# Kernel tuning notes

Measured on AMD Instinct MI355X. Metric: run time of the kernel, lower is better.

## Reference

```python
import jax, jax.numpy as jnp
from jax import lax

D_MODEL = 2048
BATCH = 4
SEQ = 2048
DEPTH = 2

CTX_LEN = 256
GRID_W = 64
MLA_HEADS = 6
MLA_Q_RANK = 512
MLA_KV_RANK = 512
MLA_NOPE = 128
MLA_ROPE = 64
MLA_V = 128
MLA_QK = MLA_NOPE + MLA_ROPE
MLA_OUT = MLA_HEADS * MLA_V
CONV_DIM = 512
CONV_WIDTH = 3
NA_HEADS = 6
NA_HEAD_DIM = 128
NA_DIM = NA_HEADS * NA_HEAD_DIM
NA_WIN_R = 8
NA_WIN_C = 16
MIX_DIM = MLA_OUT + CONV_DIM + NA_DIM
OFF_MLA_Q = 0
OFF_MLA_KV = OFF_MLA_Q + MLA_Q_RANK
OFF_CONV_B = OFF_MLA_KV + MLA_KV_RANK + MLA_ROPE
OFF_CONV_C = OFF_CONV_B + CONV_DIM
OFF_CONV_H = OFF_CONV_C + CONV_DIM
OFF_NA_Q = OFF_CONV_H + CONV_DIM
OFF_NA_K = OFF_NA_Q + NA_DIM
OFF_NA_V = OFF_NA_K + NA_DIM
IN_DIM = OFF_NA_V + NA_DIM
D_FF = -(-8 * D_MODEL // (3 * 256)) * 256
ROPE_THETA = 10000.0
LN_EPS = 1e-6
RMS_EPS = 1e-6
Q_BLOCK = 128
ADA_SCALE = 0.5
DEEPNORM_ALPHA = (2 * DEPTH) ** 0.25
DEEPNORM_BETA = (8 * DEPTH) ** -0.25


def layer_norm(x, g, b):
    xf = x.astype(jnp.float32)
    mu = jnp.mean(xf, axis=-1, keepdims=True)
    var = jnp.mean(jnp.square(xf - mu), axis=-1, keepdims=True)
    return ((xf - mu) * lax.rsqrt(var + LN_EPS) * g + b).astype(x.dtype)


def rms_norm(x, g):
    xf = x.astype(jnp.float32)
    return (xf * lax.rsqrt(jnp.mean(xf * xf, axis=-1, keepdims=True) + RMS_EPS) * g).astype(x.dtype)


def modulate(x, shift, scale):
    return x * (1 + scale) + shift


def heads(z, lo, n_heads, d):
    return z[..., lo:lo + n_heads * d].reshape(*z.shape[:-1], n_heads, d)


def axial_rope_tables(n_tokens, dtype):
    t = jnp.arange(n_tokens)
    row = (t // GRID_W).astype(jnp.float32)
    col = (t % GRID_W).astype(jnp.float32)
    n_freq = MLA_ROPE // 4
    inv = ROPE_THETA ** (-jnp.arange(n_freq, dtype=jnp.float32) / n_freq)
    ar = row[:, None] * inv
    ac = col[:, None] * inv
    ang = jnp.concatenate([ar, ar, ac, ac], axis=-1)
    return jnp.cos(ang).astype(dtype), jnp.sin(ang).astype(dtype)


def apply_axial_rope(x, cos, sin):
    a1, a2, b1, b2 = jnp.split(x, 4, axis=-1)
    rot = jnp.concatenate([-a2, a1, -b2, b1], axis=-1)
    return x * cos + rot * sin


def full_attention(q, k, v):
    scale = q.shape[-1] ** -0.5
    s = jnp.einsum('bqhd,bkhd->bhqk', q, k).astype(jnp.float32) * scale
    p = jax.nn.softmax(s, axis=-1).astype(v.dtype)
    return jnp.einsum('bhqk,bkhd->bqhd', p, v)


def blocked_attention(q, k, v):
    B, S, H, d = q.shape
    nb = S // Q_BLOCK
    qb = jnp.moveaxis(q.reshape(B, nb, Q_BLOCK, H, d), 1, 0)
    o = lax.map(lambda qi: full_attention(qi, k, v), qb)
    return jnp.moveaxis(o, 0, 1).reshape(B, S, H, v.shape[-1])


def mla_queries(z, g_q, w_qb):
    cq = rms_norm(z[..., OFF_MLA_Q:OFF_MLA_Q + MLA_Q_RANK], g_q)
    q = (cq @ w_qb).reshape(*z.shape[:-1], MLA_HEADS, MLA_QK)
    return q[..., :MLA_NOPE], q[..., MLA_NOPE:]


def mla_kv(z, g_kv, w_kvb):
    ckv = rms_norm(z[..., OFF_MLA_KV:OFF_MLA_KV + MLA_KV_RANK], g_kv)
    k_rope = z[..., OFF_MLA_KV + MLA_KV_RANK:OFF_CONV_B]
    kv = (ckv @ w_kvb).reshape(*z.shape[:-1], MLA_HEADS, MLA_NOPE + MLA_V)
    return kv[..., :MLA_NOPE], k_rope, kv[..., MLA_NOPE:]


def mla_keys(k_nope, k_rope):
    kr = jnp.broadcast_to(k_rope[..., None, :], k_nope.shape[:-1] + (MLA_ROPE,))
    return jnp.concatenate([k_nope, kr], axis=-1)


def gated_short_conv(z, w):
    gb = z[..., OFF_CONV_B:OFF_CONV_C]
    gc = z[..., OFF_CONV_C:OFF_CONV_H]
    h = z[..., OFF_CONV_H:OFF_NA_Q]
    u = jnp.pad(gc * h, ((0, 0), (1, 1), (0, 0)))
    y = u[:, :-2] * w[0] + u[:, 1:-1] * w[1] + u[:, 2:] * w[2]
    return gb * y


def neighbourhood_attention(q, k, v, k_ctx, v_ctx, rpb):
    B, S, H, d = q.shape
    rows = S // GRID_W
    kr = min(NA_WIN_R, rows)
    scale = d ** -0.5
    qg = q.reshape(B, rows, GRID_W, H, d)
    kg = k.reshape(B, rows, GRID_W, H, d)
    vg = v.reshape(B, rows, GRID_W, H, d)
    r = jnp.arange(rows)
    r0 = jnp.clip(r - kr // 2, 0, rows - kr)
    row_idx = r0[:, None] + jnp.arange(kr)[None, :]
    k_band = kg[:, row_idx]
    v_band = vg[:, row_idx]
    col = jnp.arange(GRID_W)
    c0 = jnp.clip(col - NA_WIN_C // 2, 0, GRID_W - NA_WIN_C)
    in_win = (col[None, :] >= c0[:, None]) & (col[None, :] < c0[:, None] + NA_WIN_C)
    dr = row_idx - r[:, None] + NA_WIN_R - 1
    dc = jnp.clip(col[None, :] - col[:, None], 1 - NA_WIN_C, NA_WIN_C - 1) + NA_WIN_C - 1
    bias = rpb[:, dr[:, None, :, None], dc[None, :, None, :]]
    s_loc = jnp.einsum('brqhd,brikhd->bhrqik', qg, k_band).astype(jnp.float32) * scale + bias.astype(jnp.float32)
    s_loc = jnp.where(in_win[:, None, :], s_loc, -jnp.inf)
    s_ctx = jnp.einsum('brqhd,bmhd->bhrqm', qg, k_ctx).astype(jnp.float32) * scale
    s = jnp.concatenate([s_loc.reshape(B, H, rows, GRID_W, kr * GRID_W), s_ctx], axis=-1)
    p = jax.nn.softmax(s, axis=-1).astype(v.dtype)
    p_loc = p[..., :kr * GRID_W].reshape(B, H, rows, GRID_W, kr, GRID_W)
    p_ctx = p[..., kr * GRID_W:]
    o = (jnp.einsum('bhrqik,brikhd->brqhd', p_loc, v_band)
         + jnp.einsum('bhrqm,bmhd->brqhd', p_ctx, v_ctx))
    return o.reshape(B, S, H, d)


def swiglu(x, w_gate, w_up, w_down):
    return (jax.nn.silu(x @ w_gate) * (x @ w_up)) @ w_down


def setup_inputs(seed: int = 0) -> dict:
    key = jax.random.key(seed)
    ks = jax.random.split(key, 24)
    L = DEPTH

    def nrm(k, shape, s):
        return jax.random.normal(k, shape, jnp.float32) * s

    return {
        'x': nrm(ks[0], (BATCH, SEQ, D_MODEL), 1.0),
        'c': nrm(ks[1], (BATCH, D_MODEL), 1.0),
        'ctx': nrm(ks[2], (BATCH, CTX_LEN, D_MODEL), 1.0),
        'c_ctx': nrm(ks[3], (D_MODEL,), 1.0),
        'ada_w': nrm(ks[4], (L, D_MODEL, 6 * D_MODEL), ADA_SCALE * D_MODEL ** -0.5),
        'ada_b': nrm(ks[5], (L, 6 * D_MODEL), 0.02),
        'w_in': nrm(ks[6], (L, D_MODEL, IN_DIM), D_MODEL ** -0.5),
        'mla_q_norm': 1.0 + nrm(ks[7], (L, MLA_Q_RANK), 0.02),
        'mla_wq_b': nrm(ks[8], (L, MLA_Q_RANK, MLA_HEADS * MLA_QK), MLA_Q_RANK ** -0.5),
        'mla_kv_norm': 1.0 + nrm(ks[9], (L, MLA_KV_RANK), 0.02),
        'mla_wkv_b': nrm(ks[10], (L, MLA_KV_RANK, MLA_HEADS * (MLA_NOPE + MLA_V)), MLA_KV_RANK ** -0.5),
        'conv_w': nrm(ks[11], (L, CONV_WIDTH, CONV_DIM), CONV_WIDTH ** -0.5),
        'na_rpb': nrm(ks[12], (L, NA_HEADS, 2 * NA_WIN_R - 1, 2 * NA_WIN_C - 1), 0.1),
        'w_out': nrm(ks[13], (L, MIX_DIM, D_MODEL), DEEPNORM_BETA * MIX_DIM ** -0.5),
        'ln1_g': 1.0 + nrm(ks[14], (L, D_MODEL), 0.02),
        'ln1_b': nrm(ks[15], (L, D_MODEL), 0.02),
        'ffn_w_gate': nrm(ks[16], (L, D_MODEL, D_FF), D_MODEL ** -0.5),
        'ffn_w_up': nrm(ks[17], (L, D_MODEL, D_FF), D_MODEL ** -0.5),
        'ffn_w_down': nrm(ks[18], (L, D_FF, D_MODEL), DEEPNORM_BETA * D_FF ** -0.5),
        'ln2_g': 1.0 + nrm(ks[19], (L, D_MODEL), 0.02),
        'ln2_b': nrm(ks[20], (L, D_MODEL), 0.02),
    }


def reference(x, c, ctx, c_ctx, ada_w, ada_b, w_in, mla_q_norm, mla_wq_b, mla_kv_norm, mla_wkv_b,
              conv_w, na_rpb, w_out, ln1_g, ln1_b, ffn_w_gate, ffn_w_up, ffn_w_down, ln2_g, ln2_b):
    B, S, _ = x.shape
    cos, sin = axial_rope_tables(S, x.dtype)
    h_ctx = ctx
    for l in range(DEPTH):
        last = l == DEPTH - 1
        sh1, sc1, g1, sh2, sc2, g2 = jnp.split(jax.nn.silu(c) @ ada_w[l] + ada_b[l], 6, axis=-1)
        csh1, csc1, cg1, csh2, csc2, cg2 = jnp.split(jax.nn.silu(c_ctx) @ ada_w[l] + ada_b[l], 6, axis=-1)

        z_lat = modulate(x, sh1[:, None], sc1[:, None]) @ w_in[l]
        z_ctx = modulate(h_ctx, csh1, csc1) @ w_in[l]

        qn, qr = mla_queries(z_lat, mla_q_norm[l], mla_wq_b[l])
        kn, kr, v = mla_kv(z_lat, mla_kv_norm[l], mla_wkv_b[l])
        q_lat = jnp.concatenate([qn, apply_axial_rope(qr, cos[:, None, :], sin[:, None, :])], axis=-1)
        k_lat = mla_keys(kn, apply_axial_rope(kr, cos, sin))
        ckn, ckr, cv = mla_kv(z_ctx, mla_kv_norm[l], mla_wkv_b[l])
        k_ctx = mla_keys(ckn, ckr)
        a_lat = blocked_attention(q_lat, jnp.concatenate([k_ctx, k_lat], axis=1),
                                  jnp.concatenate([cv, v], axis=1))

        conv_lat = gated_short_conv(z_lat, conv_w[l])

        nq = heads(z_lat, OFF_NA_Q, NA_HEADS, NA_HEAD_DIM)
        nk = heads(z_lat, OFF_NA_K, NA_HEADS, NA_HEAD_DIM)
        nv = heads(z_lat, OFF_NA_V, NA_HEADS, NA_HEAD_DIM)
        cnk = heads(z_ctx, OFF_NA_K, NA_HEADS, NA_HEAD_DIM)
        cnv = heads(z_ctx, OFF_NA_V, NA_HEADS, NA_HEAD_DIM)
        n_lat = neighbourhood_attention(nq, nk, nv, cnk, cnv, na_rpb[l])

        mix = jnp.concatenate([a_lat.reshape(B, S, MLA_OUT), conv_lat, n_lat.reshape(B, S, NA_DIM)], axis=-1)
        x_new = layer_norm(DEEPNORM_ALPHA * x + g1[:, None] * (mix @ w_out[l]), ln1_g[l], ln1_b[l])
        ffn = swiglu(modulate(x_new, sh2[:, None], sc2[:, None]), ffn_w_gate[l], ffn_w_up[l], ffn_w_down[l])
        x_new = layer_norm(DEEPNORM_ALPHA * x_new + g2[:, None] * ffn, ln2_g[l], ln2_b[l])

        if not last:
            cqn, cqr = mla_queries(z_ctx, mla_q_norm[l], mla_wq_b[l])
            a_ctx = full_attention(jnp.concatenate([cqn, cqr], axis=-1), k_ctx, cv)
            conv_ctx = gated_short_conv(z_ctx, conv_w[l])
            cnq = heads(z_ctx, OFF_NA_Q, NA_HEADS, NA_HEAD_DIM)
            n_ctx = full_attention(cnq, cnk, cnv)
            M = h_ctx.shape[1]
            mix_c = jnp.concatenate([a_ctx.reshape(B, M, MLA_OUT), conv_ctx, n_ctx.reshape(B, M, NA_DIM)], axis=-1)
            hc = layer_norm(DEEPNORM_ALPHA * h_ctx + cg1 * (mix_c @ w_out[l]), ln1_g[l], ln1_b[l])
            ffn_c = swiglu(modulate(hc, csh2, csc2), ffn_w_gate[l], ffn_w_up[l], ffn_w_down[l])
            h_ctx = layer_norm(DEEPNORM_ALPHA * hc + cg2 * ffn_c, ln2_g[l], ln2_b[l])
        x = x_new
    return x
```

## Files before the change

### kernel.hip

```cpp
#include <hip/hip_runtime.h>
#include <hip/hip_cooperative_groups.h>
#include <cstdio>
#include <cstdint>
namespace cg = cooperative_groups;

#define LAS __attribute__((address_space(3)))
typedef unsigned short bf16_t;
typedef short bf16x8 __attribute__((ext_vector_type(8)));
typedef short s16x4 __attribute__((ext_vector_type(4)));
typedef float f32x4 __attribute__((ext_vector_type(4)));
typedef float f32x16 __attribute__((ext_vector_type(16)));
typedef unsigned u32x4 __attribute__((ext_vector_type(4)));
typedef unsigned u32x2 __attribute__((ext_vector_type(2)));

constexpr int DM = 2048, NBATCH = 4, SEQ = 2048, CTXL = 256, NLAT = NBATCH * SEQ, NCTX = NBATCH * CTXL, MTOT = NLAT + NCTX;
constexpr int INDIM = 4928, ZLD = 5120, QLD = 3072, FF = 5632, MODLD = 6 * DM;
constexpr int ZC_Q = 0, ZC_KV = 512, ZC_CB = 1024, ZC_CC = 1536, ZC_CH = 2048, ZC_NQ = 2560, ZC_NK = 3328, ZC_NV = 4096, ZC_KR = 4864;
constexpr float LOG2E = 1.4426950408889634f;
constexpr float QS_MLA = 0.07216878364870323f * LOG2E;
constexpr float QS_NA = 0.08838834764831845f * LOG2E;
constexpr float DN_ALPHA = 1.4142135623730951f;
constexpr float LN_EPS = 1e-6f, RMS_EPS = 1e-6f;

constexpr size_t MiB = 1u << 20;
// ... 39 lines not shown
        const float a0 = pos * __builtin_amdgcn_exp2f(-(float)(ib + e) * 0.8304820237218406f);
        const float a1 = pos * __builtin_amdgcn_exp2f(-(float)(ib + 4 + e) * 0.8304820237218406f);
        const float c0 = __cosf(a0), s0 = __sinf(a0), c1 = __cosf(a1), s1 = __sinf(a1);
        v0[e] = v0[e] * c0 + sgn * p0 * s0; v1[e] = v1[e] * c1 + sgn * p1 * s1;
    }
}

namespace pg8 {
constexpr int BM = 256, BK = 64, HALF = 128, HTB = HALF * BK * 2, STAGE_BYTES = 8 * HTB, NXCD = 8, WGM = 8;
__host__ __device__ __forceinline__ int lds_byte(int r, int c) { const int st = (r >> 4) * 2 + (c >> 5), rr = r & 15, cc = c & 31, ob = rr * 64 + cc * 2; return st * 1024 + (ob ^ (((ob >> 9) & 1) << 5)); }
__host__ __device__ __forceinline__ void stage_rc(int b, int& R, int& C) { const int st = b / 1024, sb = b % 1024, swz = sb ^ (((sb >> 9) & 1) << 5); R = (st >> 1) * 16 + swz / 64; C = (st & 1) * 32 + (swz % 64) / 2; }
__host__ __device__ __forceinline__ int perm32(int rho) { const int n = rho >> 4, i = rho & 15; return 8 * (i >> 2) + 4 * n + (i & 3); }
struct Unit { int pm, pn; };
struct Gemm { const bf16_t* A; const bf16_t* Bt; int lda, ldb, K; int split_pn, split_off; };
struct StaticOrder {
    int nM, nN, nwg, G, c;
    __device__ void init(int nM_, int nN_, int G_, int c_) { nM = nM_; nN = nN_; nwg = nM * nN; G = G_; c = c_; }
    __device__ bool next(int i, Unit& u) const {
        const long L = (long)i * G + c; if (L >= nwg) return false;
        int wgid = (int)L; { const int q = nwg / NXCD, r = nwg % NXCD, xcd = wgid % NXCD, off = wgid / NXCD; wgid = (xcd < r ? xcd * (q + 1) : r * (q + 1) + (xcd - r) * q) + off; }
        const int nig = WGM * nN, gid = wgid / nig, fm = gid * WGM, gsz = (nM - fm) < WGM ? (nM - fm) : WGM;
        u.pm = fm + ((wgid % nig) % gsz); u.pn = (wgid % nig) / gsz; return true;
    }
};
template <class Epi>
__device__ __forceinline__ void gemm_phase(LAS unsigned char* lds, const Gemm g, const StaticOrder& S, const Epi& E, const int tid) {
    const int wid = __builtin_amdgcn_readfirstlane(tid >> 6), lane = tid & 63, wr = wid >> 2, wc = wid & 3, fr = lane & 15, fq = lane >> 4;
    const int nt = g.K / BK;
    unsigned voffA[2], voffB[2];
#pragma unroll
    for (int i = 0; i < 2; ++i) { int R, C; stage_rc(tid * 16 + i * 8192, R, C); const int Rb = (R & ~31) + perm32(R & 31);
        voffA[i] = (unsigned)(R * g.lda + C) * 2u; voffB[i] = (unsigned)(Rb * g.ldb + C) * 2u; }
    const size_t kstep = (size_t)(BK * 2);
    const size_t hstepA = (size_t)HALF * g.lda * 2, hstepB = (size_t)HALF * g.ldb * 2;
    const size_t tstepA = 2 * hstepA, tstepB = 2 * hstepB;
    const unsigned ldsw = (unsigned)wid * 1024u;
    const int aoff = lds_byte(wr * 64 + fr, fq * 8), boff = lds_byte(wc * 32 + fr, fq * 8);
#define PG8_SA(b, h) (((b) * 2 + (h)) * HTB)
#define PG8_SB(b, h) ((4 + (b) * 2 + (h)) * HTB)
#define PG8_STAGE(bufoff, gbase, voff) do { _Pragma("unroll") for (int _i = 0; _i < 2; ++_i) \
        __builtin_amdgcn_global_load_lds((const unsigned*)((const char*)(gbase) + (voff)[_i]), (LAS unsigned*)(lds + (bufoff) + ldsw + _i * 8192), 16, 0, 0); } while (0)
#define PG8_LDA(dst, b, h) do { _Pragma("unroll") for (int m = 0; m < 4; ++m) _Pragma("unroll") for (int k = 0; k < 2; ++k) dst[m][k] = *(const LAS bf16x8*)(lds + PG8_SA(b, h) + aoff + m * 2048 + k * 1024); } while (0)
#define PG8_LDB(dst, b, h) do { _Pragma("unroll") for (int n = 0; n < 2; ++n) _Pragma("unroll") for (int k = 0; k < 2; ++k) dst[n][k] = *(const LAS bf16x8*)(lds + PG8_SB(b, h) + boff + n * 2048 + k * 1024); } while (0)
#define PG8_MMA(ai, bj, At, Bt) do { __builtin_amdgcn_s_setprio(1); _Pragma("unroll") for (int m = 0; m < 4; ++m) _Pragma("unroll") for (int n = 0; n < 2; ++n) _Pragma("unroll") for (int k = 0; k < 2; ++k) \
        acc[ai][bj][m][n] = __builtin_amdgcn_mfma_f32_16x16x32_bf16(Bt[n][k], At[m][k], acc[ai][bj][m][n], 0, 0, 0); __builtin_amdgcn_s_setprio(0); } while (0)
#define PG8_WAIT_V(n) asm volatile("s_waitcnt vmcnt(" #n ")" ::: "memory")
#define PG8_WAIT_L(n) asm volatile("s_waitcnt lgkmcnt(" #n ")" ::: "memory")
#define PG8_BAR __builtin_amdgcn_s_barrier()
#define PG8_SCHED __builtin_amdgcn_sched_barrier(0)
    Unit cur, nxt; int ui = 0;
    if (!S.next(0, cur)) return;
    f32x4 acc[2][2][4][2];
#pragma unroll
    for (int a = 0; a < 2; ++a)
#pragma unroll
        for (int b = 0; b < 2; ++b)
#pragma unroll
            for (int m = 0; m < 4; ++m)
#pragma unroll
                for (int n = 0; n < 2; ++n) acc[a][b][m][n] = (f32x4){0.f, 0.f, 0.f, 0.f};
    bf16x8 At[4][2], B0[2][2], B1[2][2];
    const char* cA = (const char*)g.A + (size_t)cur.pm * tstepA + (cur.pn >= g.split_pn ? g.split_off : 0); const char* cB = (const char*)g.Bt + (size_t)cur.pn * tstepB;
    PG8_STAGE(PG8_SB(0, 0), cB, voffB); PG8_STAGE(PG8_SB(0, 1), cB + hstepB, voffB); PG8_STAGE(PG8_SA(0, 0), cA, voffA); PG8_STAGE(PG8_SA(0, 1), cA + hstepA, voffA);
    if (wr == 1) PG8_BAR;
    PG8_WAIT_V(2); PG8_BAR;
    PG8_STAGE(PG8_SB(1, 0), cB + kstep, voffB); PG8_STAGE(PG8_SA(1, 0), cA + kstep, voffA); PG8_STAGE(PG8_SB(1, 1), cB + hstepB + kstep, voffB);
    PG8_WAIT_V(6); PG8_BAR;
    for (;;) {
        const bool has_next = S.next(ui + 1, nxt);
        const char* nA = has_next ? (const char*)g.A + (size_t)nxt.pm * tstepA + (nxt.pn >= g.split_pn ? g.split_off : 0) : cA; const char* nB = has_next ? (const char*)g.Bt + (size_t)nxt.pn * tstepB : cB;
        for (int t = 0; t < nt; t += 2) {
            const bool last = (t == nt - 2);
            const char* a1 = cA + (size_t)(t + 1) * kstep;
            const char* a2 = last ? nA : cA + (size_t)(t + 2) * kstep; const char* b2 = last ? nB : cB + (size_t)(t + 2) * kstep;
            const char* a3 = a2 + kstep; const char* b3 = b2 + kstep;
            PG8_LDB(B0, 0, 0); PG8_LDB(B1, 0, 1); PG8_SCHED; PG8_LDA(At, 0, 0); PG8_STAGE(PG8_SA(1, 1), a1 + hstepA, voffA);
            PG8_WAIT_V(8); PG8_WAIT_L(0); PG8_BAR; PG8_MMA(0, 0, At, B0); PG8_MMA(0, 1, At, B1); PG8_BAR; PG8_SCHED;
            PG8_LDA(At, 0, 1); PG8_STAGE(PG8_SB(0, 0), b2, voffB); PG8_STAGE(PG8_SB(0, 1), b2 + hstepB, voffB); PG8_STAGE(PG8_SA(0, 0), a2, voffA);
            PG8_WAIT_V(8); PG8_WAIT_L(0); PG8_BAR; PG8_MMA(1, 0, At, B0); PG8_MMA(1, 1, At, B1); PG8_BAR; PG8_SCHED;
            PG8_LDB(B0, 1, 0); PG8_LDB(B1, 1, 1); PG8_SCHED; PG8_LDA(At, 1, 0); PG8_STAGE(PG8_SA(0, 1), a2 + hstepA, voffA);
            PG8_WAIT_V(8); PG8_WAIT_L(0); PG8_BAR; PG8_MMA(0, 0, At, B0); PG8_MMA(0, 1, At, B1); PG8_BAR; PG8_SCHED;
            PG8_LDA(At, 1, 1); PG8_STAGE(PG8_SB(1, 0), b3, voffB); PG8_STAGE(PG8_SB(1, 1), b3 + hstepB, voffB); PG8_STAGE(PG8_SA(1, 0), a3, voffA);
            PG8_WAIT_V(8); PG8_WAIT_L(0); PG8_BAR; PG8_MMA(1, 0, At, B0); PG8_MMA(1, 1, At, B1); PG8_BAR; PG8_SCHED;
        }
        if (wr == 0) PG8_BAR;
        E(acc, cur, wr, wc, fr, fq);
        if (!has_next) break;
#pragma unroll
        for (int a = 0; a < 2; ++a)
#pragma unroll
            for (int b = 0; b < 2; ++b)
#pragma unroll
                for (int m = 0; m < 4; ++m)
#pragma unroll
                    for (int n = 0; n < 2; ++n) acc[a][b][m][n] = (f32x4){0.f, 0.f, 0.f, 0.f};
        cur = nxt; cA = nA; cB = nB; ++ui;
        if (wr == 1) PG8_BAR;
    }
    PG8_WAIT_V(0);
    PG8_BAR;
#undef PG8_SA
#undef PG8_SB
#undef PG8_STAGE
#undef PG8_LDA
#undef PG8_LDB
#undef PG8_MMA
#undef PG8_WAIT_V
#undef PG8_WAIT_L
#undef PG8_BAR
#undef PG8_SCHED
}
}
using pg8::Unit;
typedef f32x4 AccT[2][2][4][2];

struct EpiZ {
    bf16_t* Zp; float* ssq;
    __device__ __forceinline__ void operator()(const AccT& acc, const Unit& u, int wr, int wc, int fr, int fq) const {
        const int pn = u.pn, colb = pn * 256 + wc * 32 + 8 * fq;
#pragma unroll
        for (int ai = 0; ai < 2; ++ai)
#pragma unroll
            for (int m = 0; m < 4; ++m) {
                const int row = u.pm * 256 + ai * 128 + wr * 64 + m * 16 + fr;
                f32x4 a0 = acc[ai][0][m][0], a1 = acc[ai][0][m][1], b0 = acc[ai][1][m][0], b1 = acc[ai][1][m][1];
                if (pn < 4) {
                    f32x4 q = a0 * a0 + a1 * a1 + b0 * b0 + b1 * b1; float s = (q[0] + q[1]) + (q[2] + q[3]);
                    s += __shfl_xor(s, 16); s += __shfl_xor(s, 32);
                    if (fq == 0) atomicAdd(ssq + (size_t)row * 2 + (pn >> 1), s);
                } else if (pn >= 10 && pn < 13) { a0 *= QS_NA; a1 *= QS_NA; b0 *= QS_NA; b1 *= QS_NA; }
                else if (pn == 19 && wc < 2 && u.pm < 32) { const int t = row & (SEQ - 1); rope8(a0, a1, fq, (float)(wc == 0 ? (t >> 6) : (t & 63))); }
                bf16_t* p = Zp + (size_t)row * ZLD + colb;
                *(u32x4*)p = pack8(a0, a1); *(u32x4*)(p + 128) = pack8(b0, b1);
            }
    }
};
struct EpiQKV {
    bf16_t* O; const float* ssq;
    __device__ __forceinline__ void operator()(const AccT& acc, const Unit& u, int wr, int wc, int fr, int fq) const {
        const int pn = u.pn, colb = pn * 256 + wc * 32 + 8 * fq; const bool isq = pn < 6;
#pragma unroll
        for (int ai = 0; ai < 2; ++ai)
#pragma unroll
            for (int m = 0; m < 4; ++m) {
                const int row = u.pm * 256 + ai * 128 + wr * 64 + m * 16 + fr;
                float rs = __builtin_amdgcn_rsqf(ssq[(size_t)row * 2 + (isq ? 0 : 1)] * (1.0f / 512.0f) + RMS_EPS); if (isq) rs *= QS_MLA;
                f32x4 a0 = acc[ai][0][m][0] * rs, a1 = acc[ai][0][m][1] * rs, b0 = acc[ai][1][m][0] * rs, b1 = acc[ai][1][m][1] * rs;
                bf16_t* p = O + (size_t)row * QLD + colb;
                *(u32x4*)p = pack8(a0, a1);
                if (isq) {
                    if (wc < 2) { if (u.pm < 32) { const int t = row & (SEQ - 1); rope8(b0, b1, fq, (float)(wc == 0 ? (t >> 6) : (t & 63))); } *(u32x4*)(p + 128) = pack8(b0, b1); }
                } else *(u32x4*)(p + 128) = pack8(b0, b1);
            }
    }
};
struct EpiRes {
    const float* xlat; const float* xctx; const float* gate; float* Yp;
    __device__ __forceinline__ void operator()(const AccT& acc, const Unit& u, int wr, int wc, int fr, int fq) const {
        const int bidx = u.pm < 32 ? (u.pm >> 3) : 4; const float* xr = u.pm < 32 ? xlat : xctx;
        const int colb = u.pn * 256 + wc * 32 + 8 * fq;
        const float* gp = gate + (size_t)bidx * MODLD + colb;
        const f32x4 g00 = *(const f32x4*)gp, g01 = *(const f32x4*)(gp + 4), g10 = *(const f32x4*)(gp + 128), g11 = *(const f32x4*)(gp + 132);
#pragma unroll
        for (int ai = 0; ai < 2; ++ai)
#pragma unroll
            for (int m = 0; m < 4; ++m) {
                const int row = u.pm * 256 + ai * 128 + wr * 64 + m * 16 + fr;
                const float* xp = xr + (size_t)row * DM + colb; float* yp = Yp + (size_t)row * DM + colb;
                const f32x4 x00 = *(const f32x4*)xp, x01 = *(const f32x4*)(xp + 4), x10 = *(const f32x4*)(xp + 128), x11 = *(const f32x4*)(xp + 132);
                *(f32x4*)yp = x00 * DN_ALPHA + g00 * acc[ai][0][m][0]; *(f32x4*)(yp + 4) = x01 * DN_ALPHA + g01 * acc[ai][0][m][1];
                *(f32x4*)(yp + 128) = x10 * DN_ALPHA + g10 * acc[ai][1][m][0]; *(f32x4*)(yp + 132) = x11 * DN_ALPHA + g11 * acc[ai][1][m][1];
            }
    }
};
struct EpiSwiGLU {
    bf16_t* H;
    __device__ __forceinline__ void operator()(const AccT& acc, const Unit& u, int wr, int wc, int fr, int fq) const {
        const int colb = u.pn * 128 + wc * 32 + 8 * fq;
#pragma unroll
        for (int ai = 0; ai < 2; ++ai)
#pragma unroll
            for (int m = 0; m < 4; ++m) {
                const int row = u.pm * 256 + ai * 128 + wr * 64 + m * 16 + fr;
                f32x4 h0, h1;
#pragma unroll
                for (int e = 0; e < 4; ++e) {
                    const float g0 = acc[ai][0][m][0][e], g1 = acc[ai][0][m][1][e];
                    h0[e] = g0 * __builtin_amdgcn_rcpf(1.0f + __builtin_amdgcn_exp2f(-g0 * LOG2E)) * acc[ai][1][m][0][e];
                    h1[e] = g1 * __builtin_amdgcn_rcpf(1.0f + __builtin_amdgcn_exp2f(-g1 * LOG2E)) * acc[ai][1][m][1][e];
                }
                *(u32x4*)(H + (size_t)row * FF + colb) = pack8(h0, h1);
            }
    }
};

struct AttnJob {
    const bf16_t* Q; const bf16_t* Kn; const bf16_t* Kr; const bf16_t* V; bf16_t* O;
    int ldq, ldk, ldkr, ldv, ldo;
    int q0, ctx_base, nctx_tiles, lat_base, nlat_tiles;
    int R0, krow_lo; const float* rpb;
};
__device__ __forceinline__ int crow(int i, int hi) { return (i & 3) + 8 * (i >> 2) + 4 * hi; }
__device__ __forceinline__ s16x4 vtr(const LAS unsigned char* p) { return __builtin_bit_cast(s16x4, __builtin_amdgcn_ds_read_tr16_b64_v4i16((LAS s16x4*)p)); }

template <int DQK, bool NA>
__device__ __forceinline__ void attn_unit(LAS unsigned char* lds, const AttnJob& J, const int tid) {
    constexpr int KSTR = DQK * 2 + 16, VSTR = 320, KBUF = 64 * KSTR, VBUF = 64 * VSTR, NS = DQK / 16, KCH = DQK / 8, NKC = (64 * KCH) / 512;
    constexpr int BIAS_OFF = 2 * KBUF + 2 * VBUF;
    const int lane = tid & 63, l32 = lane & 31, hi = lane >> 5;
    const int wid = __builtin_amdgcn_readfirstlane(tid >> 6);
    bf16x8 qf[NS];
    { const bf16_t* qp = J.Q + (size_t)(J.q0 + wid * 32 + l32) * J.ldq + 8 * hi;
#pragma unroll
      for (int s = 0; s < NS; ++s) qf[s] = *(const bf16x8*)(qp + 16 * s); }
    LAS float* biasL = (LAS float*)(lds + BIAS_OFF);
    if (NA) { for (int i = tid; i < 15 * 31; i += 512) biasL[i] = J.rpb[i] * LOG2E; }
    const int qc = 32 * (wid & 1) + l32, c0 = min(max(qc - 8, 0), 48), qr = J.R0 + (wid >> 1), r0 = min(max(qr - 4, 0), 24);
    f32x16 O[4];
#pragma unroll
    for (int d = 0; d < 4; ++d)
#pragma unroll
        for (int i = 0; i < 16; ++i) O[d][i] = 0.f;
    float mrun = -1e30f, lsum = 0.f;
    const int nt = J.nctx_tiles + J.nlat_tiles;
    u32x4 kreg[NKC], vreg[2];
#define ATT_LOAD(t) do { const int tb_ = (t) < J.nctx_tiles ? J.ctx_base + 64 * (t) : J.lat_base + 64 * ((t) - J.nctx_tiles); \
        _Pragma("unroll") for (int i_ = 0; i_ < NKC; ++i_) { const int c_ = tid + 512 * i_, key_ = c_ / KCH, cc_ = c_ % KCH; \
            const bf16_t* src_ = (DQK == 128 || cc_ < 16) ? J.Kn + (size_t)(tb_ + key_) * J.ldk + cc_ * 8 : J.Kr + (size_t)(tb_ + key_) * J.ldkr + (cc_ - 16) * 8; kreg[i_] = *(const u32x4*)src_; } \
        _Pragma("unroll") for (int i_ = 0; i_ < 2; ++i_) { const int c_ = tid + 512 * i_, key_ = c_ >> 4, cc_ = c_ & 15; vreg[i_] = *(const u32x4*)(J.V + (size_t)(tb_ + key_) * J.ldv + cc_ * 8); } } while (0)
#define ATT_STORE(buf) do { \
        _Pragma("unroll") for (int i_ = 0; i_ < NKC; ++i_) { const int c_ = tid + 512 * i_, key_ = c_ / KCH, cc_ = c_ % KCH; *(LAS u32x4*)(lds + (buf) * KBUF + key_ * KSTR + cc_ * 16) = kreg[i_]; } \
        _Pragma("unroll") for (int i_ = 0; i_ < 2; ++i_) { const int c_ = tid + 512 * i_, key_ = c_ >> 4, cc_ = c_ & 15; *(LAS u32x4*)(lds + 2 * KBUF + (buf) * VBUF + key_ * VSTR + cc_ * 16) = vreg[i_]; } } while (0)
    ATT_LOAD(0);
    for (int t = 0; t < nt; ++t) {
        const int buf = t & 1;
        ATT_STORE(buf);
        if (t + 1 < nt) ATT_LOAD(t + 1);
        __syncthreads();
        bool active = true; int dr = 0;
        if (NA && t >= J.nctx_tiles) { const int kr = J.krow_lo + (t - J.nctx_tiles); active = (kr >= r0) && (kr < r0 + 8); dr = kr - qr + 7; }
        if (active) {
            const LAS unsigned char* Kb = lds + buf * KBUF + l32 * KSTR + 16 * hi;
            const LAS unsigned char* Vb = lds + 2 * KBUF + buf * VBUF + (4 * hi + ((lane & 15) >> 2)) * VSTR + ((lane >> 4) & 1) * 32 + (lane & 3) * 8;
            f32x16 S[2];
#pragma unroll
            for (int kb = 0; kb < 2; ++kb) {
#pragma unroll
                for (int i = 0; i < 16; ++i) S[kb][i] = 0.f;
#pragma unroll
                for (int s = 0; s < NS; ++s) { const bf16x8 kf = *(const LAS bf16x8*)(Kb + kb * 32 * KSTR + 32 * s); S[kb] = __builtin_amdgcn_mfma_f32_32x32x16_bf16(kf, qf[s], S[kb], 0, 0, 0); }
            }
            if (NA && t >= J.nctx_tiles) {
                int wb = 4 * hi - c0; asm volatile("" : "+v"(wb));
                const LAS float* brow = biasL + dr * 31 + 15 - qc + 4 * hi;
#pragma unroll
                for (int kb = 0; kb < 2; ++kb)
#pragma unroll
                    for (int i = 0; i < 16; ++i) { const int kcc = 32 * kb + (i & 3) + 8 * (i >> 2); const bool inw = (unsigned)(kcc + wb) < 16u;
                        const float bv = brow[kcc]; S[kb][i] = inw ? S[kb][i] + bv : -1e30f; }
            }
            float mx = S[0][0];
#pragma unroll
            for (int i = 1; i < 16; ++i) mx = fmaxf(mx, S[0][i]);
#pragma unroll
            for (int i = 0; i < 16; ++i) mx = fmaxf(mx, S[1][i]);
            mx = fmaxf(mx, __shfl_xor(mx, 32));
            const float mnew = fmaxf(mrun, mx), alpha = __builtin_amdgcn_exp2f(mrun - mnew); mrun = mnew;
            float ps = 0.f;
#pragma unroll
            for (int kb = 0; kb < 2; ++kb)
#pragma unroll
                for (int i = 0; i < 16; ++i) { S[kb][i] = __builtin_amdgcn_exp2f(S[kb][i] - mnew); ps += S[kb][i]; }
            lsum = lsum * alpha + ps;
#pragma unroll
            for (int d = 0; d < 4; ++d)
#pragma unroll
                for (int i = 0; i < 16; ++i) O[d][i] *= alpha;
#pragma unroll
            for (int kb = 0; kb < 2; ++kb)
#pragma unroll
                for (int s = 0; s < 2; ++s) {
                    u32x4 pw; pw.x = cvt_pk_bf16(S[kb][8 * s], S[kb][8 * s + 1]); pw.y = cvt_pk_bf16(S[kb][8 * s + 2], S[kb][8 * s + 3]); pw.z = cvt_pk_bf16(S[kb][8 * s + 4], S[kb][8 * s + 5]); pw.w = cvt_pk_bf16(S[kb][8 * s + 6], S[kb][8 * s + 7]);
                    const bf16x8 pf = __builtin_bit_cast(bf16x8, pw);
#pragma unroll
                    for (int d = 0; d < 4; ++d) {
                        const LAS unsigned char* vp = Vb + (32 * kb + 16 * s) * VSTR + d * 64;
                        const s16x4 lo = vtr(vp), hh = vtr(vp + 8 * VSTR);
                        const bf16x8 vf = __builtin_shufflevector(lo, hh, 0, 1, 2, 3, 4, 5, 6, 7);
                        O[d] = __builtin_amdgcn_mfma_f32_32x32x16_bf16(vf, pf, O[d], 0, 0, 0);
                    }
                }
        }
    }
#undef ATT_LOAD
#undef ATT_STORE
    lsum += __shfl_xor(lsum, 32);
    const float inv = 1.0f / lsum;
    bf16_t* op = J.O + (size_t)(J.q0 + wid * 32 + l32) * J.ldo + 4 * hi;
#pragma unroll
    for (int d = 0; d < 4; ++d)
#pragma unroll
        for (int j = 0; j < 4; ++j) { u32x2 w; w.x = cvt_pk_bf16(O[d][4 * j] * inv, O[d][4 * j + 1] * inv); w.y = cvt_pk_bf16(O[d][4 * j + 2] * inv, O[d][4 * j + 3] * inv);
            *(u32x2*)(op + 32 * d + 8 * j) = w; }
}

struct Args {
    const float* in[21]; float* out; unsigned char* ws; int ph_lo, ph_hi;
};
constexpr int NPHASE = 18;
#ifndef MK_EN
#define MK_EN 0xFFFF
#endif
#define EN(k) (((MK_EN) >> (k)) & 1)

__device__ __forceinline__ void transpose_item(const float* W, int N, int K, bf16_t* WT, int dst_row0, int k0, int n0, const float* kscale, LAS float* scr, int lane) {
#pragma unroll 8
    for (int i = 0; i < 32; ++i) { const int kk = 2 * i + (lane >> 5); float v = W[(size_t)(k0 + kk) * N + n0 + (lane & 31)]; if (kscale) v *= kscale[k0 + kk]; scr[kk * 33 + (lane & 31)] = v; }
    LDS_WAIT();
    const int c = lane & 7;
#pragma unroll
    for (int j = 0; j < 4; ++j) { const int n = (lane >> 3) + 8 * j; const LAS float* s = scr + (8 * c) * 33 + n;
        u32x4 o; o.x = cvt_pk_bf16(s[0 * 33], s[1 * 33]); o.y = cvt_pk_bf16(s[2 * 33], s[3 * 33]); o.z = cvt_pk_bf16(s[4 * 33], s[5 * 33]); o.w = cvt_pk_bf16(s[6 * 33], s[7 * 33]);
        *(u32x4*)(WT + (size_t)(dst_row0 + n) * K + k0 + 8 * c) = o; }
    LDS_WAIT();
}

template <bool DO_LN>
__device__ __forceinline__ void row_pass(const float* yrow, const float* lg, const float* lb, float* xout, bf16_t* xm, const float* sh, const float* sc, int lane) {
    f32x4 v[8];
#pragma unroll
    for (int j = 0; j < 8; ++j) v[j] = *(const f32x4*)(yrow + 4 * lane + 256 * j);
    if (DO_LN) {
        float s = 0.f;
#pragma unroll
        for (int j = 0; j < 8; ++j) s += (v[j][0] + v[j][1]) + (v[j][2] + v[j][3]);
        const float mean = wave_sum(s) * (1.0f / DM); float q = 0.f;
#pragma unroll
        for (int j = 0; j < 8; ++j) { v[j] = v[j] - mean; q += (v[j][0] * v[j][0] + v[j][1] * v[j][1]) + (v[j][2] * v[j][2] + v[j][3] * v[j][3]); }
        const float rstd = 1.0f / sqrtf(wave_sum(q) * (1.0f / DM) + LN_EPS);
#pragma unroll
        for (int j = 0; j < 8; ++j) { const f32x4 g = *(const f32x4*)(lg + 4 * lane + 256 * j), b = *(const f32x4*)(lb + 4 * lane + 256 * j); v[j] = v[j] * rstd * g + b; }
        if (xout) {
#pragma unroll
            for (int j = 0; j < 8; ++j) *(f32x4*)(xout + 4 * lane + 256 * j) = v[j];
        }
    }
    if (xm) {
#pragma unroll
        for (int j = 0; j < 8; ++j) { const f32x4 a = *(const f32x4*)(sc + 4 * lane + 256 * j), b = *(const f32x4*)(sh + 4 * lane + 256 * j); const f32x4 o = v[j] * (a + 1.0f) + b;
            u32x2 w; w.x = cvt_pk_bf16(o[0], o[1]); w.y = cvt_pk_bf16(o[2], o[3]); *(u32x2*)(xm + 4 * lane + 256 * j) = w; }
    }
}

typedef const __attribute__((address_space(4))) Args* KArgP;
__device__ __forceinline__ void run_phase(const int ph, LAS unsigned char* lds, const KArgP ap0, const int G, const int bx) {
        int tid = threadIdx.x; asm volatile("" : "+v"(tid));
        const int lane = tid & 63, wave = __builtin_amdgcn_readfirstlane(tid >> 6);
        KArgP ap = ap0; asm volatile("" : "+s"(ap));
        unsigned char* ws = ap->ws;
#define x_in (ap->in[0])
#define c_in (ap->in[1])
#define ctx_in (ap->in[2])
#define cctx_in (ap->in[3])
#define ada_w (ap->in[4])
#define ada_b (ap->in[5])
#define w_in (ap->in[6])
#define q_norm (ap->in[7])
#define wq_b (ap->in[8])
#define kv_norm (ap->in[9])
#define wkv_b (ap->in[10])
#define conv_w (ap->in[11])
#define na_rpb (ap->in[12])
#define w_out (ap->in[13])
#define ln1_g (ap->in[14])
#define ln1_b (ap->in[15])
#define w_gate (ap->in[16])
#define w_up (ap->in[17])
#define w_down (ap->in[18])
#define ln2_g (ap->in[19])
#define ln2_b (ap->in[20])
#define ctl ((unsigned*)(ws + WS_CTL))
#define SSQ ((float*)(ws + WS_SSQ))
#define MOD ((float*)(ws + WS_MOD))
#define XM ((bf16_t*)(ws + WS_XM))
#define Z ((bf16_t*)(ws + WS_Z))
#define QKV ((bf16_t*)(ws + WS_QKV))
#define HB ((bf16_t*)(ws + WS_H))
#define MIX ((bf16_t*)(ws + WS_MIX))
#define Y ((float*)(ws + WS_Y))
#define XMID ((float*)(ws + WS_XMID))
#define X1 ((float*)(ws + WS_X1))
        if (ph == 0) { if (EN(0)) {
            for (int i = bx * 512 + tid; i < 1024; i += G * 512) ctl[i] = 0u;
            for (int i = bx * 512 + tid; i < 2 * MTOT * 2; i += G * 512) SSQ[i] = 0.f;
            {
                LAS float* sL = (LAS float*)lds; LAS float* red = (LAS float*)(lds + 40960);
                if (bx < 192) {
                    for (int i = tid; i < 5 * DM; i += 512) { const int b = i >> 11, k = i & (DM - 1); const float v = (b < 4) ? c_in[b * DM + k] : cctx_in[k]; sL[i] = v / (1.0f + __expf(-v)); }
                    __syncthreads();
                    for (int job = bx; job < 192; job += G) {
                        const int l = job / 96, col0 = (job % 96) * 128, c4 = tid & 31, ks = tid >> 5;
                        const float* Wp = ada_w + ((size_t)l * DM + ks * 128) * MODLD + col0 + c4 * 4;
                        f32x4 a0 = {0.f, 0.f, 0.f, 0.f}, a1 = a0, a2 = a0, a3 = a0, a4 = a0;
#pragma unroll 8
                        for (int k = 0; k < 128; ++k) { const f32x4 w = *(const f32x4*)(Wp + (size_t)k * MODLD); const int kk = ks * 128 + k;
                            a0 += w * sL[kk]; a1 += w * sL[DM + kk]; a2 += w * sL[2 * DM + kk]; a3 += w * sL[3 * DM + kk]; a4 += w * sL[4 * DM + kk]; }
                        *(LAS f32x4*)(red + (ks * 5 + 0) * 128 + c4 * 4) = a0; *(LAS f32x4*)(red + (ks * 5 + 1) * 128 + c4 * 4) = a1; *(LAS f32x4*)(red + (ks * 5 + 2) * 128 + c4 * 4) = a2;
                        *(LAS f32x4*)(red + (ks * 5 + 3) * 128 + c4 * 4) = a3; *(LAS f32x4*)(red + (ks * 5 + 4) * 128 + c4 * 4) = a4;
                        __syncthreads();
                        for (int i = tid; i < 640; i += 512) { const int b = i >> 7, cc = i & 127; float s = ada_b[(size_t)l * MODLD + col0 + cc];
#pragma unroll
                            for (int k2 = 0; k2 < 16; ++k2) s += red[(k2 * 5 + b) * 128 + cc];
                            MOD[((size_t)l * 5 + b) * MODLD + col0 + cc] = s; }
                        __syncthreads();
                    }
                }
                __syncthreads();
            }
            {
                LAS float* scr = (LAS float*)(lds + wave * 16384);
                const int gw = bx * 8 + wave, NGW = G * 8;
                constexpr int I_IN = 32 * 154, I_Q = 8 * 36, I_KV = 8 * 48, I_O = 32 * 64, I_G = 32 * 176, I_D = 88 * 64, I_LAYER = I_IN + I_Q + I_KV + I_O + 2 * I_G + I_D;
                for (int it = gw; it < 2 * I_LAYER; it += NGW) {
                    const int l = it / I_LAYER; int r = it % I_LAYER;
                    unsigned char* wl = ws + WS_W + (size_t)l * W_LAYER;
                    if (r < I_IN) { const int kb = r / 154, n0 = (r % 154) * 32; const int d0 = n0 < 1024 ? n0 : (n0 < 1088 ? n0 + 3840 : n0 - 64);
                        transpose_item(w_in + (size_t)l * DM * INDIM, INDIM, DM, (bf16_t*)(wl + W_IN), d0, kb * 64, n0, nullptr, scr, lane); continue; } r -= I_IN;
                    if (r < I_Q) { const int kb = r / 36, n0 = (r % 36) * 32; const int d0 = (n0 / 192) * 256 + (n0 % 192);
                        transpose_item(wq_b + (size_t)l * 512 * 1152, 1152, 512, (bf16_t*)(wl + W_QKV), d0, kb * 64, n0, q_norm + l * 512, scr, lane); continue; } r -= I_Q;
                    if (r < I_KV) { const int kb = r / 48, n0 = (r % 48) * 32;
                        transpose_item(wkv_b + (size_t)l * 512 * 1536, 1536, 512, (bf16_t*)(wl + W_QKV), 1536 + n0, kb * 64, n0, kv_norm + l * 512, scr, lane); continue; } r -= I_KV;
                    if (r < I_O) { const int kb = r / 64, n0 = (r % 64) * 32;
                        transpose_item(w_out + (size_t)l * DM * DM, DM, DM, (bf16_t*)(wl + W_O), n0, kb * 64, n0, nullptr, scr, lane); continue; } r -= I_O;
                    if (r < I_G) { const int kb = r / 176, n0 = (r % 176) * 32; const int d0 = (n0 / 128) * 256 + (n0 % 128);
                        transpose_item(w_gate + (size_t)l * DM * FF, FF, DM, (bf16_t*)(wl + W_GU), d0, kb * 64, n0, nullptr, scr, lane); continue; } r -= I_G;
                    if (r < I_G) { const int kb = r / 176, n0 = (r % 176) * 32; const int d0 = (n0 / 128) * 256 + 128 + (n0 % 128);
                        transpose_item(w_up + (size_t)l * DM * FF, FF, DM, (bf16_t*)(wl + W_GU), d0, kb * 64, n0, nullptr, scr, lane); continue; } r -= I_G;
                    { const int kb = r / 64, n0 = (r % 64) * 32;
                        transpose_item(w_down + (size_t)l * FF * DM, DM, FF, (bf16_t*)(wl + W_D), n0, kb * 64, n0, nullptr, scr, lane); }
                }
                const u32x4 z4 = {0u, 0u, 0u, 0u};
                for (int i = bx * 512 + tid; i < 2 * (192 * 256 + 384 * 64); i += G * 512) {
                    const int l = i / (192 * 256 + 384 * 64); int r = i % (192 * 256 + 384 * 64); unsigned char* wl = ws + WS_W + (size_t)l * W_LAYER;
                    if (r < 192 * 256) { *(u32x4*)((bf16_t*)(wl + W_IN) + (size_t)(4928 + r / 256) * DM + (r % 256) * 8) = z4; }
                    else { r -= 192 * 256; const int rr = r / 64, h = rr / 64, j = rr % 64; *(u32x4*)((bf16_t*)(wl + W_QKV) + (size_t)(h * 256 + 192 + j) * 512 + (r % 64) * 8) = z4; }
                }
            }
        } } else if (ph == 1) { if (EN(1))
            for (int row = bx * 8 + wave; row < MTOT; row += G * 8) {
                const int bidx = row < NLAT ? (row >> 11) : 4; const float* src = row < NLAT ? x_in + (size_t)row * DM : ctx_in + (size_t)(row - NLAT) * DM;
                const float* mod = MOD + (size_t)bidx * MODLD;
                row_pass<false>(src, nullptr, nullptr, nullptr, XM + (size_t)row * DM, mod, mod + DM, lane);
            }
        } else {
            const int l = (ph - 2) >> 3, sub = (ph - 2) & 7; const bool last = (l == 1);
            unsigned char* wl = ws + WS_W + (size_t)l * W_LAYER;
            float* ssq = SSQ + (size_t)l * MTOT * 2;
            const float* modl = MOD + (size_t)l * 5 * MODLD;
            const int nMpost = last ? 32 : 36;
            if (sub == 0) { if (EN(2)) {
                pg8::Gemm g{XM, (const bf16_t*)(wl + W_IN), DM, DM, DM, 1 << 30, 0}; pg8::StaticOrder S; S.init(36, 20, G, bx);
                EpiZ E{Z, ssq}; pg8::gemm_phase(lds, g, S, E, tid);
            } } else if (sub == 1) { if (EN(3)) {
                pg8::Gemm g{Z + ZC_Q, (const bf16_t*)(wl + W_QKV), ZLD, 512, 512, 6, 512 * 2}; pg8::StaticOrder S; S.init(36, 12, G, bx);
                EpiQKV E{QKV, ssq}; pg8::gemm_phase(lds, g, S, E, tid);
            } } else if (sub == 2) { if (EN(4)) {
                unsigned* ctr = ctl + 64 * (1 + l);
                const int nctxq = last ? 0 : 24, nconv = last ? 128 : 144;
                const int J_NA = 192, J_MC = 384, J_NC = J_MC + nctxq, J_CV = J_NC + nctxq, J_END = J_CV + nconv;
                LAS int* jobslot = (LAS int*)(lds + JOB_OFF);
                for (;;) {
                    __syncthreads();
                    if (tid == 0) *jobslot = (int)atomicAdd(ctr, 1u);
                    __syncthreads();
                    const int job = __builtin_amdgcn_readfirstlane(*jobslot);
                    if (job >= J_END) break;
                    int tj = tid; asm volatile("" : "+v"(tj));
                    AttnJob J; J.R0 = 0; J.krow_lo = 0; J.rpb = nullptr; J.ldo = DM;
                    if (job < J_NA) {
                        const int b = job / 48, h = (job / 8) % 6, qb = job % 8;
                        J.Q = QKV + h * 256; J.ldq = QLD; J.Kn = QKV + 1536 + h * 256; J.ldk = QLD; J.Kr = Z + ZC_KR; J.ldkr = ZLD; J.V = QKV + 1536 + h * 256 + 128; J.ldv = QLD;
                        J.O = MIX + h * 128; J.q0 = b * SEQ + qb * 256; J.ctx_base = NLAT + b * CTXL; J.nctx_tiles = 4; J.lat_base = b * SEQ; J.nlat_tiles = 32;
                        if (EN(10)) attn_unit<192, false>(lds, J, tj);
                    } else if (job < J_MC) {
                        const int j = job - J_NA, b = j / 48, h = (j / 8) % 6, rb = j % 8, R0 = 4 * rb;
                        const int klo = min(max(R0 - 4, 0), 24), khi = min(max(R0 - 1, 0), 24) + 7;
                        J.Q = Z + ZC_NQ + h * 128; J.ldq = ZLD; J.Kn = Z + ZC_NK + h * 128; J.ldk = ZLD; J.Kr = nullptr; J.ldkr = 0; J.V = Z + ZC_NV + h * 128; J.ldv = ZLD;
                        J.O = MIX + 1280 + h * 128; J.q0 = b * SEQ + 256 * rb; J.ctx_base = NLAT + b * CTXL; J.nctx_tiles = 4; J.lat_base = b * SEQ + 64 * klo; J.nlat_tiles = khi - klo + 1;
                        J.R0 = R0; J.krow_lo = klo; J.rpb = na_rpb + ((size_t)l * 6 + h) * 15 * 31;
                        if (EN(11)) attn_unit<128, true>(lds, J, tj);
                    } else if (job < J_NC) {
                        const int j = job - J_MC, b = j / 6, h = j % 6;
                        J.Q = QKV + h * 256; J.ldq = QLD; J.Kn = QKV + 1536 + h * 256; J.ldk = QLD; J.Kr = Z + ZC_KR; J.ldkr = ZLD; J.V = QKV + 1536 + h * 256 + 128; J.ldv = QLD;
                        J.O = MIX + h * 128; J.q0 = NLAT + b * CTXL; J.ctx_base = NLAT + b * CTXL; J.nctx_tiles = 4; J.lat_base = 0; J.nlat_tiles = 0;
                        if (EN(10)) attn_unit<192, false>(lds, J, tj);
                    } else if (job < J_CV) {
                        const int j = job - J_NC, b = j / 6, h = j % 6;
                        J.Q = Z + ZC_NQ + h * 128; J.ldq = ZLD; J.Kn = Z + ZC_NK + h * 128; J.ldk = ZLD; J.Kr = nullptr; J.ldkr = 0; J.V = Z + ZC_NV + h * 128; J.ldv = ZLD;
                        J.O = MIX + 1280 + h * 128; J.q0 = NLAT + b * CTXL; J.ctx_base = NLAT + b * CTXL; J.nctx_tiles = 4; J.lat_base = 0; J.nlat_tiles = 0;
                        if (EN(12)) attn_unit<128, false>(lds, J, tj);
                    } else {
                        const int cj = job - J_CV; const float* cw = conv_w + (size_t)l * 3 * 512;
                        for (int it = tj; it < 64 * 64; it += 512) {
                            const int row = cj * 64 + (it >> 6), ch = (it & 63) * 8;
                            const int pos = row < NLAT ? (row & (SEQ - 1)) : ((row - NLAT) & (CTXL - 1)), len = row < NLAT ? SEQ : CTXL;
                            const bf16_t* zr = Z + (size_t)row * ZLD;
                            const u32x4 zz = {0u, 0u, 0u, 0u};
                            const u32x4 gb = *(const u32x4*)(zr + ZC_CB + ch);
                            const u32x4 c1 = *(const u32x4*)(zr + ZC_CC + ch), h1 = *(const u32x4*)(zr + ZC_CH + ch);
                            const u32x4 c0v = pos > 0 ? *(const u32x4*)(zr - ZLD + ZC_CC + ch) : zz, h0v = pos > 0 ? *(const u32x4*)(zr - ZLD + ZC_CH + ch) : zz;
                            const u32x4 c2 = pos < len - 1 ? *(const u32x4*)(zr + ZLD + ZC_CC + ch) : zz, h2 = pos < len - 1 ? *(const u32x4*)(zr + ZLD + ZC_CH + ch) : zz;
                            const f32x4 w0a = *(const f32x4*)(cw + ch), w0b = *(const f32x4*)(cw + ch + 4), w1a = *(const f32x4*)(cw + 512 + ch), w1b = *(const f32x4*)(cw + 512 + ch + 4);
                            const f32x4 w2a = *(const f32x4*)(cw + 1024 + ch), w2b = *(const f32x4*)(cw + 1024 + ch + 4);
                            u32x4 o;
#pragma unroll
                            for (int e = 0; e < 4; ++e) {
                                const float wl0 = e < 2 ? w0a[2 * e] : w0b[2 * e - 4], wh0 = e < 2 ? w0a[2 * e + 1] : w0b[2 * e - 3];
                                const float wl1 = e < 2 ? w1a[2 * e] : w1b[2 * e - 4], wh1 = e < 2 ? w1a[2 * e + 1] : w1b[2 * e - 3];
                                const float wl2 = e < 2 ? w2a[2 * e] : w2b[2 * e - 4], wh2 = e < 2 ? w2a[2 * e + 1] : w2b[2 * e - 3];
                                const float ylo = bflo(c0v[e]) * bflo(h0v[e]) * wl0 + bflo(c1[e]) * bflo(h1[e]) * wl1 + bflo(c2[e]) * bflo(h2[e]) * wl2;
                                const float yhi = bfhi(c0v[e]) * bfhi(h0v[e]) * wh0 + bfhi(c1[e]) * bfhi(h1[e]) * wh1 + bfhi(c2[e]) * bfhi(h2[e]) * wh2;
                                o[e] = cvt_pk_bf16(bflo(gb[e]) * ylo, bfhi(gb[e]) * yhi);
                            }
                            *(u32x4*)(MIX + (size_t)row * DM + 768 + ch) = o;
                        }
                    }
                }
            } } else if (sub == 3) { if (EN(5)) {
                pg8::Gemm g{MIX, (const bf16_t*)(wl + W_O), DM, DM, DM, 1 << 30, 0}; pg8::StaticOrder S; S.init(nMpost, 8, G, bx);
                EpiRes E{l == 0 ? x_in : X1, l == 0 ? ctx_in - (size_t)NLAT * DM : X1, modl + 2 * DM, Y}; pg8::gemm_phase(lds, g, S, E, tid);
            } } else if (sub == 4) { if (EN(6)) {
                for (int row = bx * 8 + wave; row < nMpost * 256; row += G * 8) {
                    const int bidx = row < NLAT ? (row >> 11) : 4; const float* mod = modl + (size_t)bidx * MODLD;
                    row_pass<true>(Y + (size_t)row * DM, ln1_g + l * DM, ln1_b + l * DM, XMID + (size_t)row * DM, XM + (size_t)row * DM, mod + 3 * DM, mod + 4 * DM, lane);
                }
            } } else if (sub == 5) { if (EN(7)) {
                pg8::Gemm g{XM, (const bf16_t*)(wl + W_GU), DM, DM, DM, 1 << 30, 0}; pg8::StaticOrder S; S.init(nMpost, 44, G, bx);
                EpiSwiGLU E{HB}; pg8::gemm_phase(lds, g, S, E, tid);
            } } else if (sub == 6) { if (EN(8)) {
                pg8::Gemm g{HB, (const bf16_t*)(wl + W_D), FF, FF, FF, 1 << 30, 0}; pg8::StaticOrder S; S.init(nMpost, 8, G, bx);
                EpiRes E{XMID, XMID, modl + 5 * DM, Y}; pg8::gemm_phase(lds, g, S, E, tid);
            } } else { if (EN(9)) {
                for (int row = bx * 8 + wave; row < nMpost * 256; row += G * 8) {
                    const int bidx = row < NLAT ? (row >> 11) : 4;
                    if (!last) { const float* mod = MOD + (size_t)(5 + bidx) * MODLD;
                        row_pass<true>(Y + (size_t)row * DM, ln2_g + l * DM, ln2_b + l * DM, X1 + (size_t)row * DM, XM + (size_t)row * DM, mod, mod + DM, lane); }
                    else row_pass<true>(Y + (size_t)row * DM, ln2_g + l * DM, ln2_b + l * DM, ap->out + (size_t)row * DM, nullptr, nullptr, nullptr, lane);
                }
            } }
        }
}
__global__ void __launch_bounds__(512, 2) mega_fwd(Args args) {
    extern __shared__ __attribute__((aligned(16))) unsigned char lds_raw[];
    LAS unsigned char* lds = (LAS unsigned char*)lds_raw;
    cg::grid_group grid = cg::this_grid();
    const int G = gridDim.x, bx = blockIdx.x;
    const KArgP ap0 = (KArgP)__builtin_amdgcn_kernarg_segment_ptr();
    const int lo = ap0->ph_lo, hi_ph = ap0->ph_hi;
#define RUN(k) if (lo <= (k) && (k) < hi_ph) { run_phase((k), lds, ap0, G, bx); if ((k) + 1 < hi_ph) grid.sync(); }
    RUN(0) RUN(1) RUN(2) RUN(3) RUN(4) RUN(5) RUN(6) RUN(7) RUN(8) RUN(9) RUN(10) RUN(11) RUN(12) RUN(13) RUN(14) RUN(15) RUN(16) RUN(17)
#undef RUN
}

#ifndef MK_PER_PHASE
#define MK_PER_PHASE 0
#endif
extern "C" void kernel_launch(void* const* d_in, const int* in_sizes, int n_in, void* d_out, int out_size, void* d_ws, size_t ws_size, hipStream_t stream) {
    static int grid = 0;
    if (grid == 0) {
        if (n_in != 21 || ws_size < WS_END) { fprintf(stderr, "kernel_launch: expected 21 inputs and >= %zu bytes of workspace; got %d, %zu\n", (size_t)WS_END, n_in, ws_size); grid = -1; return; }
        int dev = 0, cus = 0, per_cu = 0;
        (void)hipGetDevice(&dev); (void)hipDeviceGetAttribute(&cus, hipDeviceAttributeMultiprocessorCount, dev);
        if (hipFuncSetAttribute((const void*)mega_fwd, hipFuncAttributeMaxDynamicSharedMemorySize, LDS_BYTES) != hipSuccess) { fprintf(stderr, "kernel_launch: hipFuncSetAttribute failed\n"); grid = -1; return; }
        if (hipOccupancyMaxActiveBlocksPerMultiprocessor(&per_cu, (const void*)mega_fwd, 512, LDS_BYTES) != hipSuccess || per_cu < 1) { fprintf(stderr, "kernel_launch: occupancy query says %d blocks per CU\n", per_cu); per_cu = 1; }
        (void)hipGetLastError();
        grid = cus;
        if (grid > cus * per_cu) grid = cus * per_cu;
    }
    if (grid < 0) return;
    Args a{};
    for (int i = 0; i < 21; ++i) a.in[i] = (const float*)d_in[i];
    a.out = (float*)d_out; a.ws = (unsigned char*)d_ws;
#if MK_PER_PHASE
    for (int ph = 0; ph < NPHASE; ++ph) { a.ph_lo = ph; a.ph_hi = ph + 1; void* kargs[] = {&a};
        hipError_t e = hipLaunchCooperativeKernel((const void*)mega_fwd, dim3(grid), dim3(512), kargs, LDS_BYTES, stream);
        if (e != hipSuccess) { fprintf(stderr, "launch %d failed: %s\n", ph, hipGetErrorString(e)); break; } }
#else
    a.ph_lo = 0; a.ph_hi = NPHASE; void* kargs[] = {&a};
    hipError_t e = hipLaunchCooperativeKernel((const void*)mega_fwd, dim3(grid), dim3(512), kargs, LDS_BYTES, stream);
    if (e != hipSuccess) fprintf(stderr, "cooperative launch failed: %s (grid %d)\n", hipGetErrorString(e), grid);
#endif
}
```

Baseline: 2.719 ms.

## Replace cooperative grid.sync with hierarchical per-XCD atomic barrier

Adds a two-level software grid barrier. Blocks first count arrivals per XCD (chiplet ID read from a hardware register), then one leader per XCD arrives at a top-level counter, and the others spin on a per-XCD generation word. The first phase boundary still uses grid.sync, which also lets every block register its XCD count. After that the custom barrier replaces grid.sync to cut cross-die atomic contention at each of the many phase boundaries. The control-area clear is widened to cover the barrier words. This adds spin-timeout escape logic and risks subtle memory-ordering or deadlock issues.

```diff
diff --git a/kernel.hip b/kernel.hip
--- a/kernel.hip
+++ b/kernel.hip
@@ -365,6 +365,68 @@
 #pragma unroll
         for (int j = 0; j < 4; ++j) { u32x2 w; w.x = cvt_pk_bf16(O[d][4 * j] * inv, O[d][4 * j + 1] * inv); w.y = cvt_pk_bf16(O[d][4 * j + 2] * inv, O[d][4 * j + 3] * inv);
             *(u32x2*)(op + 32 * d + 8 * j) = w; }
+}
+
+
+#define XB_TMO      128
+#define XB_XCNT(j)  (256  + 64 * (j))
+#define XB_XSUB(j)  (1280 + 64 * (j))
+#define XB_XGEN(j)  (2304 + 64 * (j))
+#define XB_TOP      3328
+#define XB_TOPGEN   3392
+#define XCD_BAR_WORDS 3456
+#define XB_SPIN_CAP (1u << 20)
+__device__ __forceinline__ unsigned xb_ld(unsigned* p)              { return __hip_atomic_load(p, __ATOMIC_RELAXED, __HIP_MEMORY_SCOPE_AGENT); }
+__device__ __forceinline__ unsigned xb_add(unsigned* p, unsigned v) { return __hip_atomic_fetch_add(p, v, __ATOMIC_RELAXED, __HIP_MEMORY_SCOPE_AGENT); }
+__device__ __forceinline__ unsigned xb_xcc_id() { return (unsigned)__builtin_amdgcn_s_getreg((3 << 11) | 20) & 0xFu; }
+#define XB_SPIN(cond, bar) do { unsigned _sp = 0; while (cond) { __builtin_amdgcn_s_sleep(1); \
+    if ((++_sp & 255u) == 0u) { if (xb_ld(&(bar)[XB_TMO])) break; if (_sp > XB_SPIN_CAP) { atomicAdd(&(bar)[XB_TMO], 1u); break; } } } } while (0)
+struct XcdBarrier { unsigned* bar; unsigned x; volatile LAS unsigned* st; };
+__device__ __forceinline__ XcdBarrier xcd_barrier_post(unsigned* bar, volatile LAS unsigned* st) {
+    XcdBarrier b; b.bar = bar; b.x = xb_xcc_id(); b.st = st;
+    if (threadIdx.x == 0) (void)xb_add(&bar[XB_XCNT(b.x)], 1u);
+    return b;
+}
+__device__ __forceinline__ void xcd_barrier_complete(unsigned* bar, unsigned x, unsigned& nloc, unsigned& nx) {
+    const unsigned G = gridDim.x * gridDim.y * gridDim.z;
+    unsigned sum, cnt, mine, sp = 0u;
+    for (;;) {
+        sum = 0u; cnt = 0u; mine = 0u;
+#pragma unroll
+        for (unsigned j = 0; j < 16; ++j) { const unsigned c = xb_ld(&bar[XB_XCNT(j)]); sum += c; cnt += (c > 0u) ? 1u : 0u; mine = (j == x) ? c : mine; }
+        if (sum == G) break;
+        __builtin_amdgcn_s_sleep(1);
+        if ((++sp & 255u) == 0u) { if (xb_ld(&bar[XB_TMO])) break; if (sp > XB_SPIN_CAP) { atomicAdd(&bar[XB_TMO], 1u); break; } }
+    }
+    nloc = mine > 0u ? mine : 1u; nx = cnt > 0u ? cnt : 1u;
+}
+__device__ __forceinline__ void xcd_barrier(const XcdBarrier& b) {
+    asm volatile("s_waitcnt vmcnt(0)" ::: "memory");
+    __syncthreads();
+    if (threadIdx.x == 0) {
+        unsigned* bar = b.bar;
+        __builtin_amdgcn_s_waitcnt(0);
+        unsigned nloc = b.st[0], nx = b.st[1];
+        if (nloc == 0u) { xcd_barrier_complete(bar, b.x, nloc, nx); b.st[0] = nloc; b.st[1] = nx; }
+        const unsigned old = xb_add(&bar[XB_XSUB(b.x)], 1u);
+        const unsigned gen = old / nloc;
+        if (old + 1u == (gen + 1u) * nloc) {
+            __builtin_amdgcn_fence(__ATOMIC_RELEASE, "agent");
+            asm volatile("s_waitcnt vmcnt(0)" ::: "memory");
+            const unsigned og = xb_add(&bar[XB_TOP], 1u);
+            const unsigned tg = og / nx;
+            if (og + 1u == (tg + 1u) * nx) xb_add(&bar[XB_TOPGEN], 1u);
+            else XB_SPIN(xb_ld(&bar[XB_TOPGEN]) == tg, bar);
+            __builtin_amdgcn_fence(__ATOMIC_ACQUIRE, "agent");
+            xb_add(&bar[XB_XGEN(b.x)], 1u);
+            asm volatile("s_waitcnt vmcnt(0)" ::: "memory");
+        } else {
+            XB_SPIN(xb_ld(&bar[XB_XGEN(b.x)]) == gen, bar);
+            __builtin_amdgcn_fence(__ATOMIC_ACQUIRE, "agent");
+            asm volatile("s_waitcnt vmcnt(0)" ::: "memory");
+        }
+    }
+    __syncthreads();
 }
 
 struct Args {
@@ -454,7 +516,7 @@
 #define XMID ((float*)(ws + WS_XMID))
 #define X1 ((float*)(ws + WS_X1))
         if (ph == 0) { if (EN(0)) {
-            for (int i = bx * 512 + tid; i < 1024; i += G * 512) ctl[i] = 0u;
+            for (int i = bx * 512 + tid; i < 8192; i += G * 512) ctl[i] = 0u;
             for (int i = bx * 512 + tid; i < 2 * MTOT * 2; i += G * 512) SSQ[i] = 0.f;
             {
                 LAS float* sL = (LAS float*)lds; LAS float* red = (LAS float*)(lds + 40960);
@@ -620,7 +682,11 @@
     const int G = gridDim.x, bx = blockIdx.x;
     const KArgP ap0 = (KArgP)__builtin_amdgcn_kernarg_segment_ptr();
     const int lo = ap0->ph_lo, hi_ph = ap0->ph_hi;
-#define RUN(k) if (lo <= (k) && (k) < hi_ph) { run_phase((k), lds, ap0, G, bx); if ((k) + 1 < hi_ph) grid.sync(); }
+    volatile LAS unsigned* bst = (volatile LAS unsigned*)(lds + JOB_OFF + 64);
+    if (threadIdx.x == 0) { bst[0] = 0u; bst[1] = 0u; }
+    __syncthreads();
+    XcdBarrier xb; xb.bar = (unsigned*)(ap0->ws + WS_CTL) + 4096; xb.x = 0; xb.st = bst;
+#define RUN(k) if (lo <= (k) && (k) < hi_ph) { run_phase((k), lds, ap0, G, bx); if ((k) + 1 < hi_ph) { if ((k) == lo) { grid.sync(); xb = xcd_barrier_post(xb.bar, bst); } else xcd_barrier(xb); } }
     RUN(0) RUN(1) RUN(2) RUN(3) RUN(4) RUN(5) RUN(6) RUN(7) RUN(8) RUN(9) RUN(10) RUN(11) RUN(12) RUN(13) RUN(14) RUN(15) RUN(16) RUN(17)
 #undef RUN
 }
```

After: 2.362 ms. 13.1% less time.
